# Performance work log

Hardware: AMD Instinct MI355X
Metric: run time of the kernel (lower is better)

## Reference

```python
"""Hybrid bidirectional encoder trunk with parallel head groups (Hymba-style).

Two consecutive layers are applied, with the same parameter arrays, to two request groups:
  x_prompt (BATCH, SEQ, D_MODEL), c_prompt (BATCH, D_MODEL)      -> y_prompt (BATCH, SEQ, D_MODEL)
  x_sample (DEC_BATCH, DEC_SEQ, D_MODEL), c_sample (DEC_BATCH, D_MODEL) -> y_sample (DEC_BATCH, DEC_SEQ, D_MODEL)
Each layer: adaLN-modulated RMSNorm -> one combined input projection whose columns are
partitioned among four parallel mixers (bidirectional chunked GLA, FNet Fourier mixing,
GQA with QK-RMSNorm and 2-D axial rotary, chunked gMLP spatial gating) plus a SiLU gate
path -> concat -> one output projection -> post RMSNorm -> gated residual add.
"""
import jax, jax.numpy as jnp
from jax import lax
import numpy as np

D_MODEL = 1024
BATCH = 4
SEQ = 4096
DEPTH = 2
DEC_BATCH = 2
DEC_SEQ = 8192

GRID_W = 64
A_HEADS = 4
A_DK = 32
A_DV = 64
A_W = A_HEADS * A_DV
A_KW = A_HEADS * A_DK
GLA_RANK = 16
GLA_GATE_NORM = 16.0
GLA_CHUNK = 64
B_GROUPS = 4
B_GC = 64
B_W = B_GROUPS * B_GC
C_HEADS = 8
C_KV = 2
C_HD = 64
C_W = C_HEADS * C_HD
C_KVW = C_KV * C_HD
Q_BLOCK = 128
ROPE_AXIS_DIM = C_HD // 2
ROPE_THETA = 10000.0
D_GROUPS = 4
D_GC = 64
D_W = D_GROUPS * D_GC
SGU_CHUNK = 128
D_MIX = A_W + B_W + C_W + D_W
IN_SPLITS = (A_KW, A_KW, A_W, 2 * GLA_RANK, B_W, C_W, C_KVW, C_KVW, D_W, D_W, D_MIX)
D_IN = 2 * A_KW + A_W + 2 * GLA_RANK + B_W + C_W + 2 * C_KVW + 2 * D_W + D_MIX
EPS = 1e-6


def rms_norm(x, g):
    xf = x.astype(jnp.float32)
    y = xf * lax.rsqrt(jnp.mean(xf * xf, axis=-1, keepdims=True) + EPS)
    return (y * g.astype(jnp.float32)).astype(x.dtype)


def gla_chunked(q, k, v, g, strict):
    """Chunked gated linear attention over positions (one direction).
    q, k, g: (B, N, H, dk); v: (B, N, H, dv); g = log forget gates (<= 0).
    o_t = sum_{s<=t (s<t if strict)} (q_t * prod_{r=s+1..t} a_r) . k_s  v_s
    """
    bsz, n, h, dk = q.shape
    dv = v.shape[-1]
    nc = n // GLA_CHUNK

    def chunks(t):
        return t.astype(jnp.float32).reshape(bsz, nc, GLA_CHUNK, h, t.shape[-1]).transpose(1, 0, 3, 2, 4)

    qc, kc, vc, gc = chunks(q), chunks(k), chunks(v), chunks(g)
    mask = jnp.tril(jnp.ones((GLA_CHUNK, GLA_CHUNK), dtype=bool), k=-1 if strict else 0)

    def step(state, inp):
        qi, ki, vi, gi = inp
        b = jnp.cumsum(gi, axis=-2)
        inter = jnp.einsum('bhtd,bhdv->bhtv', qi * jnp.exp(b), state)
        diff = b[:, :, :, None, :] - b[:, :, None, :, :]
        decay = jnp.exp(jnp.where(mask[:, :, None], diff, -jnp.inf))
        scores = jnp.einsum('bhtd,bhsd,bhtsd->bhts', qi, ki, decay)
        intra = jnp.einsum('bhts,bhsv->bhtv', scores, vi)
        b_last = b[:, :, -1:, :]
        state = jnp.exp(b_last[:, :, 0, :])[..., None] * state + jnp.einsum(
            'bhsd,bhsv->bhdv', ki * jnp.exp(b_last - b), vi)
        return state, inter + intra

    state0 = jnp.zeros((bsz, h, dk, dv), jnp.float32)
    _, out = lax.scan(step, state0, (qc, kc, vc, gc))
    return out.transpose(1, 0, 3, 2, 4).reshape(bsz, n, h, dv)


def gla_branch(q, k, v, lr, wg2_f, bg_f, wg2_b, bg_b, onorm_g):
    bsz, n, _ = q.shape
    q = q.reshape(bsz, n, A_HEADS, A_DK) * (A_DK ** -0.5)
    k = k.reshape(bsz, n, A_HEADS, A_DK)
    v = v.reshape(bsz, n, A_HEADS, A_DV)
    lr_f, lr_b = jnp.split(lr, 2, axis=-1)

    def log_gate(lr_d, w2, b2):
        logits = (lr_d @ w2 + b2).astype(jnp.float32)
        return (jax.nn.log_sigmoid(logits) / GLA_GATE_NORM).reshape(bsz, n, A_HEADS, A_DK)

    o_f = gla_chunked(q, k, v, log_gate(lr_f, wg2_f, bg_f), strict=False)
    flip = lambda t: jnp.flip(t, axis=1)
    o_b = flip(gla_chunked(flip(q), flip(k), flip(v), flip(log_gate(lr_b, wg2_b, bg_b)), strict=True))
    o = rms_norm(o_f + o_b, onorm_g)
    return o.reshape(bsz, n, A_W).astype(v.dtype)


def fnet_branch(u, fnet_w):
    bsz, n, _ = u.shape
    uf = u.astype(jnp.float32).reshape(bsz, n, B_GROUPS, B_GC)
    mixed = jnp.real(jnp.fft.fft2(uf, axes=(1, 3), norm="ortho"))
    return mixed.reshape(bsz, n, B_W).astype(u.dtype) @ fnet_w


def axial_rope_angles(n_tokens):
    rows = n_tokens // GRID_W
    row = jnp.repeat(jnp.arange(rows, dtype=jnp.float32), GRID_W)
    col = jnp.tile(jnp.arange(GRID_W, dtype=jnp.float32), rows)
    freqs = ROPE_THETA ** (-jnp.arange(0, ROPE_AXIS_DIM, 2, dtype=jnp.float32) / ROPE_AXIS_DIM)
    ang = jnp.concatenate([row[:, None] * freqs, col[:, None] * freqs], axis=-1)
    return jnp.cos(ang), jnp.sin(ang)


def apply_rope(x, cos, sin):
    xf = x.astype(jnp.float32).reshape(*x.shape[:-1], C_HD // 2, 2)
    x0, x1 = xf[..., 0], xf[..., 1]
    c = cos[None, :, None, :]
    s = sin[None, :, None, :]
    out = jnp.stack([x0 * c - x1 * s, x0 * s + x1 * c], axis=-1).reshape(x.shape)
    return out.astype(x.dtype)


def attention_branch(q, k, v, qn_g, kn_g):
    bsz, n, _ = q.shape
    nb = n // Q_BLOCK
    grp = C_HEADS // C_KV
    q = rms_norm(q.reshape(bsz, n, C_HEADS, C_HD), qn_g)
    k = rms_norm(k.reshape(bsz, n, C_KV, C_HD), kn_g)
    v = v.reshape(bsz, n, C_KV, C_HD)
    cos, sin = axial_rope_angles(n)
    q = apply_rope(q, cos, sin)
    k = apply_rope(k, cos, sin)
    qb = q.reshape(bsz, nb, Q_BLOCK, C_KV, grp, C_HD).transpose(1, 0, 3, 4, 2, 5)
    kt = k.transpose(0, 2, 1, 3)
    vt = v.transpose(0, 2, 1, 3)
    scale = C_HD ** -0.5

    def attend_block(qblk):
        s = jnp.einsum('bkgqd,bksd->bkgqs', qblk, kt).astype(jnp.float32) * scale
        p = jax.nn.softmax(s, axis=-1)
        return jnp.einsum('bkgqs,bksd->bkgqd', p.astype(vt.dtype), vt)

    o = lax.map(attend_block, qb)
    return o.transpose(1, 0, 4, 2, 3, 5).reshape(bsz, n, C_W)


def sgu_branch(u, v, norm_g, w_s, b_s):
    bsz, n, _ = u.shape
    nch = n // SGU_CHUNK
    vn = rms_norm(v, norm_g).reshape(bsz, nch, SGU_CHUNK, D_GROUPS, D_GC)
    mixed = jnp.einsum('gts,bnsgc->bntgc', w_s, vn) + b_s.T[None, None, :, :, None]
    return u * mixed.reshape(bsz, n, D_W)


def hybrid_layer(x, c, ada_w, ada_b, pre_g, post_g, w_in, gla_wg2_f, gla_bg_f, gla_wg2_b, gla_bg_b,
                 gla_onorm_g, fnet_w, q_norm_g, k_norm_g, sgu_norm_g, sgu_w, sgu_b, w_out):
    shift, scale, gate = jnp.split(jax.nn.silu(c) @ ada_w + ada_b, 3, axis=-1)
    h = rms_norm(x, pre_g) * (1 + scale[:, None, :]) + shift[:, None, :]
    proj = h @ w_in
    splits = [int(i) for i in np.cumsum(IN_SPLITS)[:-1]]
    a_q, a_k, a_v, a_lr, b_u, c_q, c_k, c_v, d_u, d_v, z = jnp.split(proj, splits, axis=-1)
    out_a = gla_branch(a_q, a_k, a_v, a_lr, gla_wg2_f, gla_bg_f, gla_wg2_b, gla_bg_b, gla_onorm_g)
    out_b = fnet_branch(b_u, fnet_w)
    out_c = attention_branch(c_q, c_k, c_v, q_norm_g, k_norm_g)
    out_d = sgu_branch(d_u, d_v, sgu_norm_g, sgu_w, sgu_b)
    mixed = jnp.concatenate([out_a, out_b, out_c, out_d], axis=-1) * jax.nn.silu(z)
    y = rms_norm(mixed @ w_out, post_g)
    return x + gate[:, None, :] * y


def setup_inputs(seed: int = 0) -> dict:
    key = jax.random.key(seed)
    ks = jax.random.split(key, 21)
    f32 = jnp.float32
    nrm = lambda k, shape, s: jax.random.normal(k, shape, f32) * s
    return {
        "x_prompt": nrm(ks[0], (BATCH, SEQ, D_MODEL), 1.0),
        "x_sample": nrm(ks[1], (DEC_BATCH, DEC_SEQ, D_MODEL), 1.0),
        "c_prompt": nrm(ks[2], (BATCH, D_MODEL), 1.0),
        "c_sample": nrm(ks[3], (DEC_BATCH, D_MODEL), 1.0),
        "ada_w": nrm(ks[4], (DEPTH, D_MODEL, 3 * D_MODEL), 0.5 * D_MODEL ** -0.5),
        "ada_b": nrm(ks[5], (DEPTH, 3 * D_MODEL), 0.02),
        "norm_pre_g": 1.0 + nrm(ks[6], (DEPTH, D_MODEL), 0.02),
        "norm_post_g": 1.0 + nrm(ks[7], (DEPTH, D_MODEL), 0.02),
        "w_in": nrm(ks[8], (DEPTH, D_MODEL, D_IN), D_MODEL ** -0.5),
        "gla_wg2_f": nrm(ks[9], (DEPTH, GLA_RANK, A_KW), GLA_RANK ** -0.5),
        "gla_bg_f": nrm(ks[10], (DEPTH, A_KW), 0.1),
        "gla_wg2_b": nrm(ks[11], (DEPTH, GLA_RANK, A_KW), GLA_RANK ** -0.5),
        "gla_bg_b": nrm(ks[12], (DEPTH, A_KW), 0.1),
        "gla_onorm_g": 1.0 + nrm(ks[13], (DEPTH, A_DV), 0.02),
        "fnet_w": nrm(ks[14], (DEPTH, B_W, B_W), B_W ** -0.5),
        "q_norm_g": 1.0 + nrm(ks[15], (DEPTH, C_HD), 0.02),
        "k_norm_g": 1.0 + nrm(ks[16], (DEPTH, C_HD), 0.02),
        "sgu_norm_g": 1.0 + nrm(ks[17], (DEPTH, D_W), 0.02),
        "sgu_w": nrm(ks[18], (DEPTH, D_GROUPS, SGU_CHUNK, SGU_CHUNK), SGU_CHUNK ** -0.5),
        "sgu_b": 1.0 + nrm(ks[19], (DEPTH, D_GROUPS, SGU_CHUNK), 0.02),
        "w_out": nrm(ks[20], (DEPTH, D_MIX, D_MODEL), D_MIX ** -0.5),
    }


def reference(x_prompt, x_sample, c_prompt, c_sample, ada_w, ada_b, norm_pre_g, norm_post_g, w_in,
              gla_wg2_f, gla_bg_f, gla_wg2_b, gla_bg_b, gla_onorm_g, fnet_w, q_norm_g, k_norm_g,
              sgu_norm_g, sgu_w, sgu_b, w_out):
    y_prompt = x_prompt
    y_sample = x_sample
    for l in range(DEPTH):
        layer_params = (ada_w[l], ada_b[l], norm_pre_g[l], norm_post_g[l], w_in[l],
                        gla_wg2_f[l], gla_bg_f[l], gla_wg2_b[l], gla_bg_b[l], gla_onorm_g[l],
                        fnet_w[l], q_norm_g[l], k_norm_g[l], sgu_norm_g[l], sgu_w[l], sgu_b[l], w_out[l])
        y_prompt = hybrid_layer(y_prompt, c_prompt, *layer_params)
        y_sample = hybrid_layer(y_sample, c_sample, *layer_params)
    return (y_prompt, y_sample)
```

## Files before the change

### kernel.hip

```cpp
#include <hip/hip_runtime.h>
#include <hip/hip_cooperative_groups.h>
#include <cstdio>
#include <cstdint>
namespace cg = cooperative_groups;
__device__ __forceinline__ int otid() { int t = threadIdx.x; asm volatile("" : "+v"(t)); return t; }
namespace pg8 {
#define PG8_LAS __attribute__((address_space(3)))
typedef unsigned short bf16_t;
typedef short bf16x8 __attribute__((ext_vector_type(8)));
typedef float f32x4 __attribute__((ext_vector_type(4)));
typedef unsigned u32x4 __attribute__((ext_vector_type(4)));
constexpr int BM = 256, BK = 64, HALF = 128, HTB = HALF * BK * 2  , STAGE_BYTES = 8 * HTB, NXCD = 8, WGM = 8;

__host__ __device__ __forceinline__ int lds_byte(int r, int c) { const int st = (r >> 4) * 2 + (c >> 5), rr = r & 15, cc = c & 31, ob = rr * 64 + cc * 2; return st * 1024 + (ob ^ (((ob >> 9) & 1) << 5)); }
__host__ __device__ __forceinline__ void stage_rc(int b, int& R, int& C) { const int st = b / 1024, sb = b % 1024, swz = sb ^ (((sb >> 9) & 1) << 5); R = (st >> 1) * 16 + swz / 64; C = (st & 1) * 32 + (swz % 64) / 2; }
__host__ __device__ __forceinline__ int perm32(int rho) { const int n = rho >> 4, i = rho & 15; return 8 * (i >> 2) + 4 * n + (i & 3); }

struct Unit { int pm, pn; };
struct Gemm { const bf16_t* A; const bf16_t* Bt; int M, N, K, lda, ldb; };

struct StaticOrder {
    int nM, nN, nwg, G, c;
    __host__ __device__ void init(int M, int N, int G_, int c_) { nM = M / BM; nN = N / BM; nwg = nM * nN; G = G_; c = c_; }
    __host__ __device__ bool next(int i, Unit& u) const {
// ... 396 lines not shown
constexpr float ATT_C2 = 0.125f * 1.4426950408889634f;

struct Params {
    const float *xp, *xs, *cp, *cs, *ada_w, *ada_b, *pre_g, *post_g, *w_in, *wg2f, *bgf, *wg2b, *bgb, *onorm_g, *fnet_w, *qn_g, *kn_g, *sgu_ng, *sgu_w, *sgu_b, *w_out;
    float* out; unsigned char* ws;
};
typedef const float* cfp;
struct Ctx { float* out; unsigned char* ws; LAS cfp* tab; };

DI float bf2f(u16 v) { return __uint_as_float((unsigned)v << 16); }
DI float bflo(unsigned w) { return __uint_as_float(w << 16); }
DI float bfhi(unsigned w) { return __uint_as_float(w & 0xffff0000u); }
DI unsigned f2bf(float f) { unsigned u = __float_as_uint(f); return (u + 0x7fffu + ((u >> 16) & 1u)) >> 16; }
DI unsigned pk2(float lo, float hi) { return f2bf(lo) | (f2bf(hi) << 16); }
DI float wave_sum(float v) {
#pragma unroll
    for (int o = 1; o < 64; o <<= 1) v += __shfl_xor(v, o);
    return v;
}
using pg8::silu_f;
DI float logsig(float x) { return fminf(x, 0.f) - log1pf(__expf(-fabsf(x))); }
DI void seq_info(int s, int& row0, int& N) { if (s < 4) { row0 = s * 4096; N = 4096; } else { row0 = 16384 + (s - 4) * 8192; N = 8192; } }
DI int row_seq(int r) { return r < 16384 ? (r >> 12) : 4 + ((r - 16384) >> 13); }
DI void unpack8(const v4u r, float (&f)[8]) { f[0] = bflo(r.x); f[1] = bfhi(r.x); f[2] = bflo(r.y); f[3] = bfhi(r.y); f[4] = bflo(r.z); f[5] = bfhi(r.z); f[6] = bflo(r.w); f[7] = bfhi(r.w); }
DI v4u pack8(const float (&f)[8]) { v4u r; r.x = pk2(f[0], f[1]); r.y = pk2(f[2], f[3]); r.z = pk2(f[4], f[5]); r.w = pk2(f[6], f[7]); return r; }
#define LDS_WAIT() asm volatile("s_waitcnt lgkmcnt(0)" ::: "memory")


typedef short bf16x8_t __attribute__((ext_vector_type(8)));
typedef float f32x4_t __attribute__((ext_vector_type(4)));
DI bf16x8_t ldfrag(const LAS u16* base, int pitch, int row0, int k0, int lane) { return *(const LAS bf16x8_t*)(base + (row0 + (lane & 15)) * pitch + k0 + 8 * (lane >> 4)); }
#define MFMA16(a, b, c) __builtin_amdgcn_mfma_f32_16x16x32_bf16((a), (b), (c), 0, 0, 0)
DI float wave_prefix(float g, int lane) {
#pragma unroll
    for (int o = 1; o < 64; o <<= 1) { const float t = __shfl_up(g, o); if (lane >= o) g += t; }
    return g; }
DI float wave_suffix(float g, int lane) {
#pragma unroll
    for (int o = 1; o < 64; o <<= 1) { const float t = __shfl_down(g, o); if (lane + o < 64) g += t; }
    return g; }
DI int win_src_col(int j) {
    if (j < 1280) return 2080 + j;
    if (j < 1792) return 800 + (j - 1280);
    if (j < 1920) return 1312 + (j - 1792);
    if (j < 2048) return 1440 + (j - 1920);
    const int q = j - 2048;
    if (q < 512) return q;
    if (q < 768) return -1;
    if (q < 1024) return 544 + (q - 768);
    if (q < 1280) return 1568 + (q - 1024);
    return 1824 + (q - 1280);
}
DI void transpose_item(const float* W, int ldw, int src_n0, int K, u16* WT, int dst_n0, int k0, LAS float* scr, int lane) {
#pragma unroll 8
    for (int i = 0; i < 32; ++i) { const int kk = 2 * i + (lane >> 5); scr[kk * 33 + (lane & 31)] = W[(size_t)(k0 + kk) * ldw + src_n0 + (lane & 31)]; }
    LDS_WAIT();
    const int c = lane & 7;
#pragma unroll
    for (int j = 0; j < 4; ++j) { const int n = (lane >> 3) + 8 * j; const LAS float* s = scr + (8 * c) * 33 + n;
        v4u o; o.x = pk2(s[0 * 33], s[1 * 33]); o.y = pk2(s[2 * 33], s[3 * 33]); o.z = pk2(s[4 * 33], s[5 * 33]); o.w = pk2(s[6 * 33], s[7 * 33]);
        *(v4u*)(WT + (size_t)(dst_n0 + n) * K + k0 + 8 * c) = o; }
    LDS_WAIT();
}
DI void phase0(const Ctx& p, LAS unsigned char* L) {
    const int tid = otid(), lane = tid & 63, wave = tid >> 6;
    const int gw = blockIdx.x * 8 + wave, NGW = gridDim.x * 8, gt = blockIdx.x * 512 + tid, NGT = gridDim.x * 512;
    LAS float* scr = (LAS float*)(L + wave * 16384);
    u16* WinT = (u16*)(p.ws + WS_WIN); u16* WoutT = (u16*)(p.ws + WS_WOUT); u16* WfT = (u16*)(p.ws + WS_WF); float* mod = (float*)(p.ws + WS_MOD);
    constexpr int I_IN = 16 * 112, I_OUT = 20 * 32, I_L = I_IN + I_OUT;
    for (int it = gw; it < 2 * I_L; it += NGW) {
        const int l = it / I_L; int r = it % I_L;
        if (r < I_IN) { const int kb = r / 112, nb = r % 112; const int src = win_src_col(nb * 32); if (src < 0) continue;
            transpose_item(p.tab[8] + (size_t)l * 1024 * 3360, 3360, src, 1024, WinT + (size_t)l * 3584 * 1024, nb * 32, kb * 64, scr, lane); }
        else { r -= I_IN; const int kb = r / 32, nb = r % 32;
            transpose_item(p.tab[20] + (size_t)l * 1280 * 1024, 1024, nb * 32, 1280, WoutT + (size_t)l * 1024 * 1280, nb * 32, kb * 64, scr, lane); }
    }
    for (int e = gt; e < 2 * 256 * 1024; e += NGT) { const int l = e >> 18, r = e & 262143, j = r >> 10, k = r & 1023, dirb = j >> 7, jj = j & 127;
        const float* wi = p.tab[8] + (size_t)l * 1024 * 3360 + (size_t)k * 3360 + 512 + dirb * 16;
        const float* w2 = (dirb ? p.tab[11] : p.tab[9]) + l * 16 * 128 + jj; float a = 0.f;
#pragma unroll
        for (int r2 = 0; r2 < 16; ++r2) a += wi[r2] * w2[r2 * 128];
        WinT[(size_t)l * 3584 * 1024 + (size_t)(2560 + j) * 1024 + k] = (u16)f2bf(a); }
    for (int e = gt; e < 2 * 256 * 512; e += NGT) { const int l = e >> 17, r = e & 131071, n = r >> 9, kk = r & 511, im = kk >> 8, g = (kk & 255) >> 6, c = kk & 63;
        const float* fw = p.tab[14] + (size_t)l * 65536 + (size_t)(g * 64) * 256 + n; float a = 0.f;
        for (int j = 0; j < 64; ++j) { const float ang = (float)((j * c) & 63) * (1.f / 32.f); const float t = im ? sinpif(ang) : cospif(ang); a += t * fw[j * 256]; }
        WfT[(size_t)l * 131072 + n * 512 + kk] = (u16)f2bf(a * 0.125f); }
    { u16* dft = (u16*)(p.ws + WS_DFT);
        for (int e = gt; e < 4096; e += NGT) { const int k = e >> 6, n = e & 63; const float a = (float)((k * n) & 63) * (1.f / 32.f); dft[e] = (u16)f2bf(cospif(a)); dft[4096 + e] = (u16)f2bf(sinpif(a)); }
        for (int e = gt; e < 16384; e += NGT) { const int k = e >> 7, n = e & 127; const float a = (float)((k * n) & 127) * (1.f / 64.f); dft[8192 + e] = (u16)f2bf(cospif(a)); dft[8192 + 16384 + e] = (u16)f2bf(sinpif(a)); } }
    __syncthreads();
    LAS float* sc = (LAS float*)L; LAS float* red = sc + 6144;
    for (int e = tid; e < 6144; e += 512) { const int s = e >> 10, k = e & 1023; const float c = s < 4 ? p.tab[2][s * 1024 + k] : p.tab[3][(s - 4) * 1024 + k]; sc[e] = c / (1.f + expf(-c)); }
    __syncthreads();
    for (int item = blockIdx.x; item < 96; item += gridDim.x) {
        const int l = item / 48, jb = item % 48, j = jb * 64 + lane, kg = wave;
        float acc[6] = {0.f, 0.f, 0.f, 0.f, 0.f, 0.f};
        const float* aw = p.tab[4] + (size_t)l * 1024 * 3072 + j;
        for (int k = kg * 128; k < kg * 128 + 128; ++k) { const float w = aw[(size_t)k * 3072];
#pragma unroll
            for (int s = 0; s < 6; ++s) acc[s] += sc[s * 1024 + k] * w; }
#pragma unroll
        for (int s = 0; s < 6; ++s) red[(kg * 6 + s) * 64 + lane] = acc[s];
        __syncthreads();
        if (tid < 384) { const int s = tid >> 6; float a = p.tab[5][l * 3072 + jb * 64 + lane];
#pragma unroll
            for (int k8 = 0; k8 < 8; ++k8) a += red[(k8 * 6 + s) * 64 + lane];
            mod[(size_t)(l * 6 + s) * 3072 + jb * 64 + lane] = a; }
        __syncthreads();
    }
}

DI void add_branch(v4f (&v)[4], const u16* urow, const float* gate, const float* pg, int lane) {
    v4f u[4]; float ss = 0.f;
#pragma unroll
    for (int j = 0; j < 4; ++j) { const v2u r = *(const v2u*)(urow + 256 * j + 4 * lane); u[j] = (v4f){bflo(r.x), bfhi(r.x), bflo(r.y), bfhi(r.y)};
        ss += (u[j].x * u[j].x + u[j].y * u[j].y) + (u[j].z * u[j].z + u[j].w * u[j].w); }
    const float rstd = 1.f / sqrtf(wave_sum(ss) * (1.f / 1024.f) + EPSN);
#pragma unroll
    for (int j = 0; j < 4; ++j) { const v4f g = *(const v4f*)(gate + 256 * j + 4 * lane), q = *(const v4f*)(pg + 256 * j + 4 * lane); v[j] += g * (u[j] * rstd * q); }
}
DI void phaseA(const Ctx& p, int l) {
    const int tid = otid(), lane = tid & 63, wave = tid >> 6, gw = blockIdx.x * 8 + wave, NGW = gridDim.x * 8;
    const float* mod = (const float*)(p.ws + WS_MOD); const u16* U0 = (const u16*)(p.ws + WS_U0); u16* HB = (u16*)(p.ws + WS_HB);
    for (int row = gw; row < T_TOK; row += NGW) {
        const int s = row_seq(row);
        const float* xr = row < 16384 ? p.tab[0] + (size_t)row * 1024 : p.tab[1] + (size_t)(row - 16384) * 1024;
        v4f v[4];
#pragma unroll
        for (int j = 0; j < 4; ++j) v[j] = *(const v4f*)(xr + 256 * j + 4 * lane);
        if (l >= 1) add_branch(v, U0 + (size_t)row * 1024, mod + (size_t)(0 * 6 + s) * 3072 + 2048, p.tab[7], lane);
        if (l == 2) { add_branch(v, HB + (size_t)row * 1024, mod + (size_t)(1 * 6 + s) * 3072 + 2048, p.tab[7] + 1024, lane);
            float* o = p.out + (size_t)row * 1024;
#pragma unroll
            for (int j = 0; j < 4; ++j) *(v4f*)(o + 256 * j + 4 * lane) = v[j];
            continue; }
        float ss = 0.f;
#pragma unroll
        for (int j = 0; j < 4; ++j) ss += (v[j].x * v[j].x + v[j].y * v[j].y) + (v[j].z * v[j].z + v[j].w * v[j].w);
        const float rstd = 1.f / sqrtf(wave_sum(ss) * (1.f / 1024.f) + EPSN);
        const float* md = mod + (size_t)(l * 6 + s) * 3072;
#pragma unroll
        for (int j = 0; j < 4; ++j) { const int col = 256 * j + 4 * lane;
            const v4f sh = *(const v4f*)(md + col), scl = *(const v4f*)(md + 1024 + col), g = *(const v4f*)(p.tab[6] + l * 1024 + col);
            const v4f h = v[j] * rstd * g * (scl + 1.f) + sh;
            v2u o; o.x = pk2(h.x, h.y); o.y = pk2(h.z, h.w); *(v2u*)(HB + (size_t)row * 1024 + col) = o; }
    }
}

DI void qk_prep(const Ctx& p, int l) {
    const int tid = otid(), lane = tid & 63, wave = tid >> 6, gw = blockIdx.x * 8 + wave, NGW = gridDim.x * 8;
    u16* P1 = (u16*)p.out; const int i = lane & 31; unsigned* KC = (unsigned*)(p.ws + WS_HB + HB_KC); unsigned* VC = (unsigned*)(p.ws + WS_HB + HB_VC);
    const float freq = exp2f(-(float)(i & 15) * (13.287712379549449f / 16.f));
    const float gq0 = p.tab[15][l * 64 + 2 * i], gq1 = p.tab[15][l * 64 + 2 * i + 1], gk0 = p.tab[16][l * 64 + 2 * i], gk1 = p.tab[16][l * 64 + 2 * i + 1];
    for (int rowb = gw * 2; rowb < T_TOK; rowb += NGW * 2) {
        unsigned wv[2][6];
#pragma unroll
        for (int r = 0; r < 2; ++r) { const unsigned* ptr = (const unsigned*)(P1 + (size_t)(rowb + r) * P1P + P1_Q);
#pragma unroll
            for (int it = 0; it < 6; ++it) wv[r][it] = ptr[it * 64 + lane]; }
#pragma unroll
        for (int r = 0; r < 2; ++r) { const int row = rowb + r;
            const int s = row_seq(row); int row0, N; seq_info(s, row0, N); const int pos = row - row0;
            const float coord = (i < 16) ? (float)(pos >> 6) : (float)(pos & 63);
            float sn, cs; sincosf(coord * freq, &sn, &cs);
            unsigned* ptr = (unsigned*)(P1 + (size_t)row * P1P + P1_Q);
            const size_t cidx = ((size_t)row0 * 2 + (size_t)(lane >> 5) * N + pos) * 32 + i;
#pragma unroll
            for (int it = 0; it < 5; ++it) { const bool isq = it < 4;
                const unsigned w = wv[r][it]; const float x0 = bflo(w), x1 = bfhi(w);
                float ss = x0 * x0 + x1 * x1;
#pragma unroll
                for (int o = 1; o < 32; o <<= 1) ss += __shfl_xor(ss, o);
                const float rstd = 1.f / sqrtf(ss * (1.f / 64.f) + EPSN);
                const float y0 = x0 * rstd * (isq ? gq0 : gk0), y1 = x1 * rstd * (isq ? gq1 : gk1);
                float o0 = y0 * cs - y1 * sn, o1 = y0 * sn + y1 * cs;
                if (isq) { ptr[it * 64 + lane] = pk2(o0 * ATT_C2, o1 * ATT_C2); } else { KC[cidx] = pk2(o0, o1); } }
            VC[cidx] = wv[r][5]; }
    }
}
DI void gla_local_item(const Ctx& p, int l, int item, LAS float* F) {
    const int tid = otid(), lane = tid & 63, w = tid >> 6; const int gc = item >> 2, h = item & 3; const size_t rb = (size_t)gc * 64;
    const u16* P2 = (const u16*)(p.ws + WS_P2);
    LAS float* Gf = F; LAS float* Gb = Gf + 2112; LAS float* Kx = Gb + 2112; LAS u16* KDT = (LAS u16*)(Kx + 2112); LAS u16* VT = KDT + 2 * 32 * 72;
    { const int t2 = tid & 255, i = t2 >> 2, c = t2 & 3; const u16* r = P2 + (rb + i) * P2P + h * 32 + c * 8; float f[8];
        if (tid < 256) { unpack8(*(const v4u*)(r + P2_AK), f);
#pragma unroll
            for (int q = 0; q < 8; ++q) Kx[i * 33 + c * 8 + q] = f[q];
            unpack8(*(const v4u*)(r + P2_GF), f);
#pragma unroll
            for (int q = 0; q < 8; ++q) Gf[i * 33 + c * 8 + q] = f[q]; }
        else { unpack8(*(const v4u*)(r + P2_GB), f);
#pragma unroll
            for (int q = 0; q < 8; ++q) Gb[i * 33 + c * 8 + q] = f[q]; } }
    { const int i = tid >> 3, c = tid & 7; const v4u raw = *(const v4u*)(P2 + (rb + i) * P2P + P2_AV + h * 64 + c * 8);
        const unsigned ww[4] = {raw.x, raw.y, raw.z, raw.w};
#pragma unroll
        for (int q = 0; q < 4; ++q) { VT[(c * 8 + 2 * q) * 72 + i] = (u16)(ww[q] & 0xffffu); VT[(c * 8 + 2 * q + 1) * 72 + i] = (u16)(ww[q] >> 16); } }
    __syncthreads();
    u16* GS = (u16*)(p.ws + WS_HB + HB_GS); float* DEC = (float*)(p.ws + WS_DEC); const size_t slot = (size_t)(gc * 4 + h) * 2;
    { const int dir = w >> 2; const float* bias = p.tab[dir ? 12 : 10] + l * 128 + h * 32; const LAS float* G = dir ? Gb : Gf;
#pragma unroll
        for (int c = 0; c < 8; ++c) { const int d = (w & 3) * 8 + c;
            float g = logsig(G[lane * 33 + d] + bias[d]) * (1.f / 16.f);
            g = dir ? wave_suffix(g, lane) : wave_prefix(g, lane);
            const float bl = __shfl(g, dir ? 0 : 63);
            KDT[(dir * 32 + d) * 72 + lane] = (u16)f2bf(Kx[lane * 33 + d] * __expf(bl - g));
            if (lane == 0) DEC[(slot + dir) * 32 + d] = __expf(bl); } }
    __syncthreads();
    { const int dir = w >> 2, mt = (w >> 1) & 1;
#pragma unroll
        for (int q = 0; q < 2; ++q) { const int nt = (w & 1) * 2 + q; f32x4_t acc = {0.f, 0.f, 0.f, 0.f};
#pragma unroll
            for (int ks = 0; ks < 2; ++ks) acc = MFMA16(ldfrag(KDT + dir * 32 * 72, 72, mt * 16, ks * 32, lane), ldfrag(VT, 72, nt * 16, ks * 32, lane), acc);
#pragma unroll
            for (int j = 0; j < 4; ++j) GS[(slot + dir) * 2048 + (mt * 16 + 4 * (lane >> 4) + j) * 64 + nt * 16 + (lane & 15)] = (u16)f2bf(acc[j]); } }
    __syncthreads();
}
DI void sgu_item(const Ctx& p, int l, int item, LAS float* F) {
    const int tid = otid(), lane = tid & 63, w = tid >> 6; const int ch = item >> 2, g = item & 3; const size_t rb = (size_t)ch * 128;
    const u16* P2 = (const u16*)(p.ws + WS_P2); u16* P1 = (u16*)p.out;
    LAS float* OUTF = F; LAS u16* WB = (LAS u16*)(F + 128 * 65); LAS u16* VNT = WB + 128 * 136;
    { const int row = tid >> 2, qt = tid & 3; const u16* dv = P2 + (rb + row) * P2P + P2_DV; float ss = 0.f; float f[8];
#pragma unroll
        for (int c = 0; c < 8; ++c) { unpack8(*(const v4u*)(dv + qt * 64 + c * 8), f);
#pragma unroll
            for (int q = 0; q < 8; ++q) ss += f[q] * f[q]; }
        ss += __shfl_xor(ss, 1); ss += __shfl_xor(ss, 2);
        const float rstd = 1.f / sqrtf(ss * (1.f / 256.f) + EPSN); const float* ng = p.tab[17] + l * 256 + g * 64 + qt * 16;
#pragma unroll
        for (int c = 0; c < 2; ++c) { unpack8(*(const v4u*)(dv + g * 64 + qt * 16 + c * 8), f);
#pragma unroll
            for (int q = 0; q < 8; ++q) VNT[(qt * 16 + c * 8 + q) * 136 + row] = (u16)f2bf(f[q] * rstd * ng[c * 8 + q]); } }
    { const float* wsrc = p.tab[18] + (size_t)(l * 4 + g) * 16384;
#pragma unroll
        for (int r = 0; r < 8; ++r) { const int idx = tid + r * 512, t = idx >> 5, s4 = (idx & 31) * 4; const v4f v = *(const v4f*)(wsrc + idx * 4);
            v2u o; o.x = pk2(v.x, v.y); o.y = pk2(v.z, v.w); *(LAS v2u*)(WB + t * 136 + s4) = o; } }
    __syncthreads();
    {
#pragma unroll
        for (int nt = 0; nt < 4; ++nt) { f32x4_t acc = {0.f, 0.f, 0.f, 0.f};
#pragma unroll
            for (int ks = 0; ks < 4; ++ks) acc = MFMA16(ldfrag(WB, 136, w * 16, ks * 32, lane), ldfrag(VNT, 136, nt * 16, ks * 32, lane), acc);
#pragma unroll
            for (int j = 0; j < 4; ++j) OUTF[(w * 16 + 4 * (lane >> 4) + j) * 65 + nt * 16 + (lane & 15)] = acc[j]; } }
    __syncthreads();
#pragma unroll
    for (int r = 0; r < 2; ++r) { const int task = tid + r * 512, t = task >> 3, c8 = (task & 7) * 8; float acc[8];
#pragma unroll
        for (int e = 0; e < 8; ++e) acc[e] = OUTF[t * 65 + c8 + e];
        const float bias = p.tab[19][(l * 4 + g) * 128 + t];
        float uu[8], zz[8]; unpack8(*(const v4u*)(P2 + (rb + t) * P2P + P2_DU + g * 64 + c8), uu);
        u16* mz = P1 + (rb + t) * P1P + 1024 + g * 64 + c8; unpack8(*(const v4u*)mz, zz);
#pragma unroll
        for (int e = 0; e < 8; ++e) acc[e] = (acc[e] + bias) * uu[e] * silu_f(zz[e]);
        *(v4u*)mz = pack8(acc); }
    __syncthreads();
}
template <int N1> DI void fnet1_body(const Ctx& p, int row0, int N, int n2, int cb, LAS float* F) {
    constexpr int PN = N1 + 8, MT = N1 / 16, NTW = MT;
    const int tid = otid(), lane = tid & 63, w = tid >> 6;
// ... 33 lines not shown
}
DI void fnet1_item(const Ctx& p, int item, LAS float* F) {
    const int s = item >> 7, r = item & 127, n2 = r >> 1, cb = r & 1; int row0, N; seq_info(s, row0, N);
    if (N == 4096) fnet1_body<64>(p, row0, N, n2, cb, F); else fnet1_body<128>(p, row0, N, n2, cb, F);
}
DI void fnet2_item(const Ctx& p, int item, LAS float* F) {
    const int tid = otid(), lane = tid & 63, w = tid >> 6; int s, k1; if (item < 256) { s = item >> 6; k1 = item & 63; } else { s = 4 + ((item - 256) >> 7); k1 = (item - 256) & 127; }
    int row0, N; seq_info(s, row0, N); const int N1 = N >> 6;
    u16* P2 = (u16*)(p.ws + WS_P2); const u16* TP = (const u16*)(p.ws + WS_HB + HB_TP); const u16* Cg = (const u16*)(p.ws + WS_DFT); const u16* Sg = Cg + 4096;
    LAS u16* BT = (LAS u16*)F; LAS u16* A1 = BT + 256 * 136; LAS u16* A2 = A1 + 64 * 136; LAS u16* OUT = BT;
#pragma unroll
    for (int r = 0; r < 8; ++r) { const int idx = tid + r * 512, n2 = idx >> 6, c = idx & 63; const v4u raw = *(const v4u*)(TP + (size_t)(row0 + k1 * 64 + n2) * 512 + c * 8);
        const unsigned ww[4] = {raw.x, raw.y, raw.z, raw.w}; const int col0 = (c & 31) * 8, kk = (c >> 5) * 64 + n2;
#pragma unroll
        for (int q = 0; q < 4; ++q) { BT[(col0 + 2 * q) * 136 + kk] = (u16)(ww[q] & 0xffffu); BT[(col0 + 2 * q + 1) * 136 + kk] = (u16)(ww[q] >> 16); } }
    { const int k2 = tid >> 3, c8 = (tid & 7) * 8; const v4u c = *(const v4u*)(Cg + k2 * 64 + c8), sv = *(const v4u*)(Sg + k2 * 64 + c8); const v4u ns = sv ^ (v4u){0x80008000u, 0x80008000u, 0x80008000u, 0x80008000u};
        *(LAS v4u*)(A1 + k2 * 136 + c8) = c; *(LAS v4u*)(A1 + k2 * 136 + 64 + c8) = sv; *(LAS v4u*)(A2 + k2 * 136 + c8) = ns; *(LAS v4u*)(A2 + k2 * 136 + 64 + c8) = c; }
    __syncthreads();
    f32x4_t acc[16]; const LAS u16* Aw = (w < 4) ? A1 : A2; const int mt = w & 3;
#pragma unroll
    for (int nt = 0; nt < 16; ++nt) { acc[nt] = (f32x4_t){0.f, 0.f, 0.f, 0.f};
#pragma unroll
        for (int ks = 0; ks < 4; ++ks) acc[nt] = MFMA16(ldfrag(Aw, 136, mt * 16, ks * 32, lane), ldfrag(BT, 136, nt * 16, ks * 32, lane), acc[nt]); }
    __syncthreads();
#pragma unroll
    for (int nt = 0; nt < 16; ++nt)
#pragma unroll
        for (int j = 0; j < 4; ++j) OUT[(mt * 16 + 4 * (lane >> 4) + j) * 512 + (w >> 2) * 256 + nt * 16 + (lane & 15)] = (u16)f2bf(acc[nt][j] * 0.125f);
    __syncthreads();
#pragma unroll
    for (int r = 0; r < 8; ++r) { const int idx = tid + r * 512, k2 = idx >> 6, c = idx & 63; const v4u v = *(const LAS v4u*)(OUT + k2 * 512 + c * 8);
        *(v4u*)(P2 + (size_t)(row0 + k1 + N1 * k2) * P2P + P2_U + c * 8) = v; }
    __syncthreads();
}
DI void gla_scan_item(const Ctx& p, int item) {
    const int tid = otid(); const int chain = item >> 2, e = (item & 3) * 512 + tid; const int s = chain >> 3, h = (chain >> 1) & 3, dir = chain & 1;
    int row0, N; seq_info(s, row0, N); const int NC = N >> 6, gc0 = row0 >> 6, d = e >> 6;
    u16* GS = (u16*)(p.ws + WS_HB + HB_GS); const float* DEC = (const float*)(p.ws + WS_DEC);
    float S = 0.f;
    for (int st = 0; st < NC; st += 32) { u16 tmp[32]; float dc[32];
#pragma unroll
        for (int u = 0; u < 32; ++u) { const int c = dir ? NC - 1 - (st + u) : st + u; const size_t slot = (size_t)((gc0 + c) * 4 + h) * 2 + dir; tmp[u] = GS[slot * 2048 + e]; dc[u] = DEC[slot * 32 + d]; }
#pragma unroll
        for (int u = 0; u < 32; ++u) { const int c = dir ? NC - 1 - (st + u) : st + u; const size_t slot = (size_t)((gc0 + c) * 4 + h) * 2 + dir; GS[slot * 2048 + e] = (u16)f2bf(S); S = dc[u] * S + bf2f(tmp[u]); } }
}
DI void gla_out_item(const Ctx& p, int l, int item, LAS float* F) {
    const int tid = otid(), lane = tid & 63, w = tid >> 6; const int gc = item >> 2, h = item & 3; const size_t rb = (size_t)gc * 64;
    const u16* P2 = (const u16*)(p.ws + WS_P2); u16* P1 = (u16*)p.out;
    LAS float* Gf = F; LAS float* Gb = Gf + 2112; LAS float* Qx = Gb + 2112; LAS float* Kx = Qx + 2112; LAS float* O = Kx + 2112;
    LAS u16* QF = (LAS u16*)(O + 64 * 65); LAS u16* KF = QF + 64 * 40; LAS u16* QB = KF + 64 * 40; LAS u16* KB = QB + 64 * 40;
    LAS u16* VT = KB + 64 * 40; LAS u16* SC = VT + 64 * 72; LAS u16* SFT = SC + 64 * 72; LAS u16* SBT = SFT + 64 * 40;
    const u16* GS = (const u16*)(p.ws + WS_HB + HB_GS); const size_t slot = (size_t)(gc * 4 + h) * 2;
    { const int t2 = tid & 255, i = t2 >> 2, c = t2 & 3; const u16* r = P2 + (rb + i) * P2P + h * 32 + c * 8; float f[8];
        LAS float* d0 = (tid < 256) ? Qx : Kx; LAS float* d1 = (tid < 256) ? Gf : Gb;
        unpack8(*(const v4u*)(r + ((tid < 256) ? P2_AQ : P2_AK)), f);
#pragma unroll
        for (int q = 0; q < 8; ++q) d0[i * 33 + c * 8 + q] = f[q];
        unpack8(*(const v4u*)(r + ((tid < 256) ? P2_GF : P2_GB)), f);
#pragma unroll
        for (int q = 0; q < 8; ++q) d1[i * 33 + c * 8 + q] = f[q]; }
    { const int i = tid >> 3, c = tid & 7; const v4u raw = *(const v4u*)(P2 + (rb + i) * P2P + P2_AV + h * 64 + c * 8);
        const unsigned ww[4] = {raw.x, raw.y, raw.z, raw.w};
#pragma unroll
        for (int q = 0; q < 4; ++q) { VT[(c * 8 + 2 * q) * 72 + i] = (u16)(ww[q] & 0xffffu); VT[(c * 8 + 2 * q + 1) * 72 + i] = (u16)(ww[q] >> 16); } }
    { const int e4 = tid * 4, d = e4 >> 6, v = e4 & 63; const v2u a = *(const v2u*)(GS + slot * 2048 + e4), b = *(const v2u*)(GS + (slot + 1) * 2048 + e4);
        SFT[(v + 0) * 40 + d] = (u16)(a.x & 0xffffu); SFT[(v + 1) * 40 + d] = (u16)(a.x >> 16); SFT[(v + 2) * 40 + d] = (u16)(a.y & 0xffffu); SFT[(v + 3) * 40 + d] = (u16)(a.y >> 16);
        SBT[(v + 0) * 40 + d] = (u16)(b.x & 0xffffu); SBT[(v + 1) * 40 + d] = (u16)(b.x >> 16); SBT[(v + 2) * 40 + d] = (u16)(b.y & 0xffffu); SBT[(v + 3) * 40 + d] = (u16)(b.y >> 16); }
    __syncthreads();
    { const int dir = w >> 2; const float* bias = p.tab[dir ? 12 : 10] + l * 128 + h * 32; const LAS float* G = dir ? Gb : Gf; LAS u16* QT = dir ? QB : QF; LAS u16* KT = dir ? KB : KF;
#pragma unroll
        for (int c = 0; c < 8; ++c) { const int d = (w & 3) * 8 + c;
            float g = logsig(G[lane * 33 + d] + bias[d]) * (1.f / 16.f);
            g = dir ? wave_suffix(g, lane) : wave_prefix(g, lane);
            QT[lane * 40 + d] = (u16)f2bf(Qx[lane * 33 + d] * 0.17677669529663687f * __expf(g));
            KT[lane * 40 + d] = (u16)f2bf(Kx[lane * 33 + d] * __expf(-g)); } }
    __syncthreads();
#pragma unroll
    for (int q = 0; q < 2; ++q) { const int id = 2 * w + q, ti = id >> 2, si = id & 3; const f32x4_t z4 = {0.f, 0.f, 0.f, 0.f}; f32x4_t acc;
        if (si < ti) acc = MFMA16(ldfrag(QF, 40, ti * 16, 0, lane), ldfrag(KF, 40, si * 16, 0, lane), z4);
        else if (si > ti) acc = MFMA16(ldfrag(QB, 40, ti * 16, 0, lane), ldfrag(KB, 40, si * 16, 0, lane), z4);
        else { const f32x4_t af = MFMA16(ldfrag(QF, 40, ti * 16, 0, lane), ldfrag(KF, 40, si * 16, 0, lane), z4), ab = MFMA16(ldfrag(QB, 40, ti * 16, 0, lane), ldfrag(KB, 40, si * 16, 0, lane), z4);
#pragma unroll
            for (int j = 0; j < 4; ++j) acc[j] = ((lane & 15) <= 4 * (lane >> 4) + j) ? af[j] : ab[j]; }
#pragma unroll
        for (int j = 0; j < 4; ++j) SC[(ti * 16 + 4 * (lane >> 4) + j) * 72 + si * 16 + (lane & 15)] = (u16)f2bf(acc[j]); }
    __syncthreads();
#pragma unroll
    for (int q = 0; q < 2; ++q) { const int id = 2 * w + q, ti = id >> 2, vi = id & 3; f32x4_t acc = {0.f, 0.f, 0.f, 0.f};
        acc = MFMA16(ldfrag(SC, 72, ti * 16, 0, lane), ldfrag(VT, 72, vi * 16, 0, lane), acc);
        acc = MFMA16(ldfrag(SC, 72, ti * 16, 32, lane), ldfrag(VT, 72, vi * 16, 32, lane), acc);
        acc = MFMA16(ldfrag(QF, 40, ti * 16, 0, lane), ldfrag(SFT, 40, vi * 16, 0, lane), acc);
        acc = MFMA16(ldfrag(QB, 40, ti * 16, 0, lane), ldfrag(SBT, 40, vi * 16, 0, lane), acc);
#pragma unroll
        for (int j = 0; j < 4; ++j) O[(ti * 16 + 4 * (lane >> 4) + j) * 65 + vi * 16 + (lane & 15)] = acc[j]; }
    __syncthreads();
    { const int t = tid >> 3, v8 = (tid & 7) * 8; float acc[8]; float ss = 0.f;
#pragma unroll
        for (int e = 0; e < 8; ++e) { acc[e] = O[t * 65 + v8 + e]; ss += acc[e] * acc[e]; }
        ss += __shfl_xor(ss, 1); ss += __shfl_xor(ss, 2); ss += __shfl_xor(ss, 4);
        const float rstd = 1.f / sqrtf(ss * (1.f / 64.f) + EPSN);
        u16* mz = P1 + (rb + t) * P1P + h * 64 + v8; float zz[8]; unpack8(*(const v4u*)mz, zz);
#pragma unroll
        for (int e = 0; e < 8; ++e) acc[e] = acc[e] * rstd * p.tab[13][l * 64 + v8 + e] * silu_f(zz[e]);
        *(v4u*)mz = pack8(acc); }
    __syncthreads();
}
#define XB_TMO      128
#define XB_XCNT(j)  (256  + 64 * (j))
#define XB_XSUB(j)  (1280 + 64 * (j))
#define XB_XGEN(j)  (2304 + 64 * (j))
#define XB_TOP      3328
#define XB_TOPGEN   3392
#define XCD_BAR_WORDS 3456
#define XB_SPIN_CAP (1u << 18)

__device__ __forceinline__ unsigned xb_ld(unsigned* p)              { return __hip_atomic_load(p, __ATOMIC_RELAXED, __HIP_MEMORY_SCOPE_AGENT); }
__device__ __forceinline__ unsigned xb_add(unsigned* p, unsigned v) { return __hip_atomic_fetch_add(p, v, __ATOMIC_RELAXED, __HIP_MEMORY_SCOPE_AGENT); }
__device__ __forceinline__ unsigned xb_xcc_id() { return (unsigned)__builtin_amdgcn_s_getreg((3 << 11) | 20) & 0xFu; }
#define XB_SPIN(cond, bar) do { unsigned _sp = 0; while (cond) { __builtin_amdgcn_s_sleep(1); \
    if ((++_sp & 255u) == 0u) { if (xb_ld(&(bar)[XB_TMO])) break; if (_sp > XB_SPIN_CAP) { atomicAdd(&(bar)[XB_TMO], 1u); break; } } } } while (0)

struct XcdBarrier {
    unsigned* bar; unsigned x;
    volatile LAS unsigned* st;
};

__device__ __forceinline__ XcdBarrier xcd_barrier_post(unsigned* bar, volatile LAS unsigned* st) {
    XcdBarrier b; b.bar = bar; b.x = xb_xcc_id(); b.st = st;
// ... 100 lines not shown
#if PH & 128
            for (int it = bid; it < 512; it += G) fnet2_item(p, it, F);
#endif
            __syncthreads();
#ifndef SKIP_ATTN
            for (int u = ((G & 7) == 0 ? (bid & 7) * (G >> 3) + (bid >> 3) : bid); u < 1024; u += G) {
                int s, h, qb;
                if (u < 512) { s = u >> 7; const int r = u & 127; h = r >> 4; qb = r & 15; } else { const int u2 = u - 512; s = 4 + (u2 >> 8); const int r = u2 & 255; h = r >> 5; qb = r & 31; }
                int row0, N; seq_info(s, row0, N);
                const attn_body::bf16* Pb = (const attn_body::bf16*)P1;
                const attn_body::bf16* KCb = (const attn_body::bf16*)(p.ws + WS_HB + HB_KC) + ((size_t)row0 * 2 + (size_t)(h >> 2) * N) * 64;
                const attn_body::bf16* VCb = (const attn_body::bf16*)(p.ws + WS_HB + HB_VC) + ((size_t)row0 * 2 + (size_t)(h >> 2) * N) * 64;
                attn_body::attn_unit<8>(Pb + (size_t)(row0 + qb * 256) * P1P + P1_Q + h * 64, KCb, VCb,
                                        (attn_body::bf16*)P1 + (size_t)(row0 + qb * 256) * P1P + 512 + h * 64, N >> 6, (char*)lds);
            }
#endif
        } else if (ph == 4) {
#if PH & 256
            for (int it = bid; it < 2048; it += G) gla_out_item(p, l, it, F);
#endif
            g.A = P2 + P2_U; g.Bt = (const u16*)(p.ws + WS_WF) + (size_t)l * 131072; g.N = 256; g.K = 512; g.lda = P2P; g.ldb = 512;
            E.mode = 2; E.O1 = P1; E.ld1 = P1P; E.col_off = 256; do_gemm = true;
        } else {
            g.A = P1; g.Bt = (const u16*)(p.ws + WS_WOUT) + (size_t)l * 1024 * 1280; g.N = 1024; g.K = 1280; g.lda = P1P; g.ldb = 1280;
            E.mode = 1; E.O1 = (l == 0) ? U0 : HB; E.ld1 = 1024; do_gemm = true;
        }
#if GM
        if (do_gemm) { pg8::StaticOrder S; S.init(T_TOK, g.N, G, bid); pg8::gemm_phase<pg8::EpiX, pg8::StaticOrder, PG8_ALIGN, PG8_SP2>(L, g, S, E); }
#endif
        xcd_barrier(xbar);
    }
#if PH & 2
    phaseA(p, 2);
#endif
}

extern "C" void kernel_launch(void* const* d_in, const int* in_sizes, int n_in, void* d_out, int out_size, void* d_ws, size_t ws_size, hipStream_t stream) {
    static int grid = 0;
    if (grid == 0) {
        if (n_in != 21 || out_size != T_TOK * 1024 || ws_size < WS_END) { fprintf(stderr, "kernel_launch: unexpected sizes n_in %d out %d ws %zu\n", n_in, out_size, ws_size); grid = -1; return; }
        int dev = 0, cus = 0, per_cu = 0;
        (void)hipGetDevice(&dev); (void)hipDeviceGetAttribute(&cus, hipDeviceAttributeMultiprocessorCount, dev);
        if (hipFuncSetAttribute((const void*)fwd_kernel, hipFuncAttributeMaxDynamicSharedMemorySize, LDS_BYTES) != hipSuccess) { fprintf(stderr, "kernel_launch: hipFuncSetAttribute failed\n"); grid = -1; return; }
        if (hipOccupancyMaxActiveBlocksPerMultiprocessor(&per_cu, (const void*)fwd_kernel, 512, LDS_BYTES) != hipSuccess || per_cu < 1) { fprintf(stderr, "kernel_launch: occupancy query gave %d\n", per_cu); per_cu = 1; }
        (void)hipGetLastError();
        grid = cus * 1;
        fprintf(stderr, "kernel_launch: grid %d (per_cu %d) ws %zu\n", grid, per_cu, ws_size);
    }
    if (grid < 0) return;
    Params p{};
    const float** pp = (const float**)&p;
    for (int i = 0; i < 21; ++i) pp[i] = (const float*)d_in[i];
    p.out = (float*)d_out; p.ws = (unsigned char*)d_ws;
    if (hipMemsetAsync((char*)d_ws + WS_BAR, 0, BAR_BYTES, stream) != hipSuccess) { fprintf(stderr, "kernel_launch: memset failed\n"); return; }
    void* args[] = {&p};
    hipError_t e = hipLaunchCooperativeKernel((const void*)fwd_kernel, dim3(grid), dim3(512), args, LDS_BYTES, stream);
    if (e != hipSuccess) fprintf(stderr, "cooperative launch failed: %s (grid %d)\n", hipGetErrorString(e), grid);
}
```

Baseline: 2.498 ms.

## Speed up weight preprocessing and GLA gate cumsum in fused kernel

Several independent changes. Weight transposes now batch their global loads into registers before writing LDS. The low-rank gate-weight product reuses a 16-float row across 16 outputs. FNet DFT folding reads cos/sin values from an LDS table instead of calling trig functions in the inner loop. The adaLN modulation GEMV is split across waves with atomicAdd into a buffer zeroed by memset, replacing block-level reductions and barriers. In both GLA item routines, logsigmoid is applied during staging and the prefix/suffix sums are done by one wave scanning columns serially in registers, replacing per-wave shuffle scans. This adds register pressure and serialises the scan onto a single wave.

```diff
diff --git a/kernel.hip b/kernel.hip
--- a/kernel.hip
+++ b/kernel.hip
@@ -472,8 +472,11 @@
     return 1824 + (q - 1280);
 }
 DI void transpose_item(const float* W, int ldw, int src_n0, int K, u16* WT, int dst_n0, int k0, LAS float* scr, int lane) {
-#pragma unroll 8
-    for (int i = 0; i < 32; ++i) { const int kk = 2 * i + (lane >> 5); scr[kk * 33 + (lane & 31)] = W[(size_t)(k0 + kk) * ldw + src_n0 + (lane & 31)]; }
+    float tv[32];
+#pragma unroll
+    for (int i = 0; i < 32; ++i) tv[i] = W[(size_t)(k0 + 2 * i + (lane >> 5)) * ldw + src_n0 + (lane & 31)];
+#pragma unroll
+    for (int i = 0; i < 32; ++i) scr[(2 * i + (lane >> 5)) * 33 + (lane & 31)] = tv[i];
     LDS_WAIT();
     const int c = lane & 7;
 #pragma unroll
@@ -495,38 +498,43 @@
         else { r -= I_IN; const int kb = r / 32, nb = r % 32;
             transpose_item(p.tab[20] + (size_t)l * 1280 * 1024, 1024, nb * 32, 1280, WoutT + (size_t)l * 1024 * 1280, nb * 32, kb * 64, scr, lane); }
     }
-    for (int e = gt; e < 2 * 256 * 1024; e += NGT) { const int l = e >> 18, r = e & 262143, j = r >> 10, k = r & 1023, dirb = j >> 7, jj = j & 127;
-        const float* wi = p.tab[8] + (size_t)l * 1024 * 3360 + (size_t)k * 3360 + 512 + dirb * 16;
-        const float* w2 = (dirb ? p.tab[11] : p.tab[9]) + l * 16 * 128 + jj; float a = 0.f;
-#pragma unroll
-        for (int r2 = 0; r2 < 16; ++r2) a += wi[r2] * w2[r2 * 128];
-        WinT[(size_t)l * 3584 * 1024 + (size_t)(2560 + j) * 1024 + k] = (u16)f2bf(a); }
-    for (int e = gt; e < 2 * 256 * 512; e += NGT) { const int l = e >> 17, r = e & 131071, n = r >> 9, kk = r & 511, im = kk >> 8, g = (kk & 255) >> 6, c = kk & 63;
-        const float* fw = p.tab[14] + (size_t)l * 65536 + (size_t)(g * 64) * 256 + n; float a = 0.f;
-        for (int j = 0; j < 64; ++j) { const float ang = (float)((j * c) & 63) * (1.f / 32.f); const float t = im ? sinpif(ang) : cospif(ang); a += t * fw[j * 256]; }
-        WfT[(size_t)l * 131072 + n * 512 + kk] = (u16)f2bf(a * 0.125f); }
+    for (int e = gt; e < 2 * 16 * 1024; e += NGT) { const int l = e >> 14, r = e & 16383, jg = r >> 10, k = r & 1023, dirb = jg >> 3, jj0 = (jg & 7) * 16;
+        const float* wi = p.tab[8] + (size_t)l * 1024 * 3360 + (size_t)k * 3360 + 512 + dirb * 16; float wv[16];
+#pragma unroll
+        for (int r2 = 0; r2 < 16; ++r2) wv[r2] = wi[r2];
+        const float* w2 = (dirb ? p.tab[11] : p.tab[9]) + l * 16 * 128 + jj0;
+        for (int q = 0; q < 16; ++q) { float a = 0.f;
+#pragma unroll
+            for (int r2 = 0; r2 < 16; ++r2) a += wv[r2] * w2[r2 * 128 + q];
+            WinT[(size_t)l * 3584 * 1024 + (size_t)(2560 + dirb * 128 + jj0 + q) * 1024 + k] = (u16)f2bf(a); } }
+    { LAS float* trig = (LAS float*)(L + 126976);
+        if (tid < 64) { trig[tid] = cospif((float)tid * (1.f / 32.f)); trig[64 + tid] = sinpif((float)tid * (1.f / 32.f)); }
+        __syncthreads();
+        for (int e = gt; e < 2 * 256 * 512; e += NGT) { const int l = e >> 17, r = e & 131071, n = r >> 9, kk = r & 511, im = kk >> 8, g = (kk & 255) >> 6, c = kk & 63;
+            const float* fw = p.tab[14] + (size_t)l * 65536 + (size_t)(g * 64) * 256 + n; const LAS float* tb = trig + im * 64; float a = 0.f;
+#pragma unroll 8
+            for (int j2 = 0; j2 < 64; ++j2) a += tb[(j2 * c) & 63] * fw[j2 * 256];
+            WfT[(size_t)l * 131072 + n * 512 + kk] = (u16)f2bf(a * 0.125f); } }
     { u16* dft = (u16*)(p.ws + WS_DFT);
         for (int e = gt; e < 4096; e += NGT) { const int k = e >> 6, n = e & 63; const float a = (float)((k * n) & 63) * (1.f / 32.f); dft[e] = (u16)f2bf(cospif(a)); dft[4096 + e] = (u16)f2bf(sinpif(a)); }
         for (int e = gt; e < 16384; e += NGT) { const int k = e >> 7, n = e & 127; const float a = (float)((k * n) & 127) * (1.f / 64.f); dft[8192 + e] = (u16)f2bf(cospif(a)); dft[8192 + 16384 + e] = (u16)f2bf(sinpif(a)); } }
     __syncthreads();
-    LAS float* sc = (LAS float*)L; LAS float* red = sc + 6144;
+    LAS float* sc = (LAS float*)L;
     for (int e = tid; e < 6144; e += 512) { const int s = e >> 10, k = e & 1023; const float c = s < 4 ? p.tab[2][s * 1024 + k] : p.tab[3][(s - 4) * 1024 + k]; sc[e] = c / (1.f + expf(-c)); }
     __syncthreads();
-    for (int item = blockIdx.x; item < 96; item += gridDim.x) {
-        const int l = item / 48, jb = item % 48, j = jb * 64 + lane, kg = wave;
+    for (int unit = gw; unit < 768; unit += NGW) {
+        const int ks = unit & 7, jb = (unit >> 3) % 48, l = unit / 384, j = jb * 64 + lane;
         float acc[6] = {0.f, 0.f, 0.f, 0.f, 0.f, 0.f};
-        const float* aw = p.tab[4] + (size_t)l * 1024 * 3072 + j;
-        for (int k = kg * 128; k < kg * 128 + 128; ++k) { const float w = aw[(size_t)k * 3072];
-#pragma unroll
-            for (int s = 0; s < 6; ++s) acc[s] += sc[s * 1024 + k] * w; }
-#pragma unroll
-        for (int s = 0; s < 6; ++s) red[(kg * 6 + s) * 64 + lane] = acc[s];
-        __syncthreads();
-        if (tid < 384) { const int s = tid >> 6; float a = p.tab[5][l * 3072 + jb * 64 + lane];
-#pragma unroll
-            for (int k8 = 0; k8 < 8; ++k8) a += red[(k8 * 6 + s) * 64 + lane];
-            mod[(size_t)(l * 6 + s) * 3072 + jb * 64 + lane] = a; }
-        __syncthreads();
+        const float* aw = p.tab[4] + (size_t)l * 1024 * 3072 + (size_t)(ks * 128) * 3072 + j;
+#pragma unroll 16
+        for (int k = 0; k < 128; ++k) { const float w = aw[(size_t)k * 3072];
+#pragma unroll
+            for (int s = 0; s < 6; ++s) acc[s] += sc[s * 1024 + ks * 128 + k] * w; }
+        if (ks == 0) { const float b = p.tab[5][l * 3072 + j];
+#pragma unroll
+            for (int s = 0; s < 6; ++s) acc[s] += b; }
+#pragma unroll
+        for (int s = 0; s < 6; ++s) atomicAdd(mod + (size_t)(l * 6 + s) * 3072 + j, acc[s]);
     }
 }
 
@@ -598,34 +606,45 @@
             VC[cidx] = wv[r][5]; }
     }
 }
+DI void gla_scan_cols(LAS float* Gf, LAS float* Gb, int lane) {
+    LAS float* G = (lane >> 5) ? Gb : Gf; const int d = lane & 31; float v[64];
+#pragma unroll
+    for (int i = 0; i < 64; ++i) v[i] = G[i * 33 + d];
+    if (lane >> 5) {
+#pragma unroll
+        for (int i = 62; i >= 0; --i) v[i] += v[i + 1];
+    } else {
+#pragma unroll
+        for (int i = 1; i < 64; ++i) v[i] += v[i - 1];
+    }
+#pragma unroll
+    for (int i = 0; i < 64; ++i) G[i * 33 + d] = v[i];
+}
 DI void gla_local_item(const Ctx& p, int l, int item, LAS float* F) {
     const int tid = otid(), lane = tid & 63, w = tid >> 6; const int gc = item >> 2, h = item & 3; const size_t rb = (size_t)gc * 64;
     const u16* P2 = (const u16*)(p.ws + WS_P2);
     LAS float* Gf = F; LAS float* Gb = Gf + 2112; LAS float* Kx = Gb + 2112; LAS u16* KDT = (LAS u16*)(Kx + 2112); LAS u16* VT = KDT + 2 * 32 * 72;
     { const int t2 = tid & 255, i = t2 >> 2, c = t2 & 3; const u16* r = P2 + (rb + i) * P2P + h * 32 + c * 8; float f[8];
-        if (tid < 256) { unpack8(*(const v4u*)(r + P2_AK), f);
-#pragma unroll
-            for (int q = 0; q < 8; ++q) Kx[i * 33 + c * 8 + q] = f[q];
-            unpack8(*(const v4u*)(r + P2_GF), f);
-#pragma unroll
-            for (int q = 0; q < 8; ++q) Gf[i * 33 + c * 8 + q] = f[q]; }
-        else { unpack8(*(const v4u*)(r + P2_GB), f);
-#pragma unroll
-            for (int q = 0; q < 8; ++q) Gb[i * 33 + c * 8 + q] = f[q]; } }
+        const int dirb = tid >> 8; const float* bias = p.tab[dirb ? 12 : 10] + l * 128 + h * 32 + c * 8; LAS float* G = dirb ? Gb : Gf;
+        unpack8(*(const v4u*)(r + (dirb ? P2_GB : P2_GF)), f);
+#pragma unroll
+        for (int q = 0; q < 8; ++q) G[i * 33 + c * 8 + q] = logsig(f[q] + bias[q]) * (1.f / 16.f);
+        if (!dirb) { unpack8(*(const v4u*)(r + P2_AK), f);
+#pragma unroll
+            for (int q = 0; q < 8; ++q) Kx[i * 33 + c * 8 + q] = f[q]; } }
     { const int i = tid >> 3, c = tid & 7; const v4u raw = *(const v4u*)(P2 + (rb + i) * P2P + P2_AV + h * 64 + c * 8);
         const unsigned ww[4] = {raw.x, raw.y, raw.z, raw.w};
 #pragma unroll
         for (int q = 0; q < 4; ++q) { VT[(c * 8 + 2 * q) * 72 + i] = (u16)(ww[q] & 0xffffu); VT[(c * 8 + 2 * q + 1) * 72 + i] = (u16)(ww[q] >> 16); } }
     __syncthreads();
+    if (w == 0) gla_scan_cols(Gf, Gb, lane);
+    __syncthreads();
     u16* GS = (u16*)(p.ws + WS_HB + HB_GS); float* DEC = (float*)(p.ws + WS_DEC); const size_t slot = (size_t)(gc * 4 + h) * 2;
-    { const int dir = w >> 2; const float* bias = p.tab[dir ? 12 : 10] + l * 128 + h * 32; const LAS float* G = dir ? Gb : Gf;
-#pragma unroll
-        for (int c = 0; c < 8; ++c) { const int d = (w & 3) * 8 + c;
-            float g = logsig(G[lane * 33 + d] + bias[d]) * (1.f / 16.f);
-            g = dir ? wave_suffix(g, lane) : wave_prefix(g, lane);
-            const float bl = __shfl(g, dir ? 0 : 63);
-            KDT[(dir * 32 + d) * 72 + lane] = (u16)f2bf(Kx[lane * 33 + d] * __expf(bl - g));
-            if (lane == 0) DEC[(slot + dir) * 32 + d] = __expf(bl); } }
+#pragma unroll
+    for (int r = 0; r < 8; ++r) { const int e = tid + r * 512, i = e & 63, d = (e >> 6) & 31, dir = e >> 11; const LAS float* G = dir ? Gb : Gf;
+        const float bl = G[(dir ? 0 : 63) * 33 + d];
+        KDT[(dir * 32 + d) * 72 + i] = (u16)f2bf(Kx[i * 33 + d] * __expf(bl - G[i * 33 + d])); }
+    if (tid < 64) { const int dir = tid >> 5, d = tid & 31; DEC[(slot + dir) * 32 + d] = __expf((dir ? Gb : Gf)[(dir ? 0 : 63) * 33 + d]); }
     __syncthreads();
     { const int dir = w >> 2, mt = (w >> 1) & 1;
 #pragma unroll
@@ -765,13 +784,13 @@
     LAS u16* VT = KB + 64 * 40; LAS u16* SC = VT + 64 * 72; LAS u16* SFT = SC + 64 * 72; LAS u16* SBT = SFT + 64 * 40;
     const u16* GS = (const u16*)(p.ws + WS_HB + HB_GS); const size_t slot = (size_t)(gc * 4 + h) * 2;
     { const int t2 = tid & 255, i = t2 >> 2, c = t2 & 3; const u16* r = P2 + (rb + i) * P2P + h * 32 + c * 8; float f[8];
-        LAS float* d0 = (tid < 256) ? Qx : Kx; LAS float* d1 = (tid < 256) ? Gf : Gb;
-        unpack8(*(const v4u*)(r + ((tid < 256) ? P2_AQ : P2_AK)), f);
+        const int dirb = tid >> 8; LAS float* d0 = dirb ? Kx : Qx; LAS float* d1 = dirb ? Gb : Gf; const float* bias = p.tab[dirb ? 12 : 10] + l * 128 + h * 32 + c * 8;
+        unpack8(*(const v4u*)(r + (dirb ? P2_AK : P2_AQ)), f);
 #pragma unroll
         for (int q = 0; q < 8; ++q) d0[i * 33 + c * 8 + q] = f[q];
-        unpack8(*(const v4u*)(r + ((tid < 256) ? P2_GF : P2_GB)), f);
-#pragma unroll
-        for (int q = 0; q < 8; ++q) d1[i * 33 + c * 8 + q] = f[q]; }
+        unpack8(*(const v4u*)(r + (dirb ? P2_GB : P2_GF)), f);
+#pragma unroll
+        for (int q = 0; q < 8; ++q) d1[i * 33 + c * 8 + q] = logsig(f[q] + bias[q]) * (1.f / 16.f); }
     { const int i = tid >> 3, c = tid & 7; const v4u raw = *(const v4u*)(P2 + (rb + i) * P2P + P2_AV + h * 64 + c * 8);
         const unsigned ww[4] = {raw.x, raw.y, raw.z, raw.w};
 #pragma unroll
@@ -780,13 +799,11 @@
         SFT[(v + 0) * 40 + d] = (u16)(a.x & 0xffffu); SFT[(v + 1) * 40 + d] = (u16)(a.x >> 16); SFT[(v + 2) * 40 + d] = (u16)(a.y & 0xffffu); SFT[(v + 3) * 40 + d] = (u16)(a.y >> 16);
         SBT[(v + 0) * 40 + d] = (u16)(b.x & 0xffffu); SBT[(v + 1) * 40 + d] = (u16)(b.x >> 16); SBT[(v + 2) * 40 + d] = (u16)(b.y & 0xffffu); SBT[(v + 3) * 40 + d] = (u16)(b.y >> 16); }
     __syncthreads();
-    { const int dir = w >> 2; const float* bias = p.tab[dir ? 12 : 10] + l * 128 + h * 32; const LAS float* G = dir ? Gb : Gf; LAS u16* QT = dir ? QB : QF; LAS u16* KT = dir ? KB : KF;
-#pragma unroll
-        for (int c = 0; c < 8; ++c) { const int d = (w & 3) * 8 + c;
-            float g = logsig(G[lane * 33 + d] + bias[d]) * (1.f / 16.f);
-            g = dir ? wave_suffix(g, lane) : wave_prefix(g, lane);
-            QT[lane * 40 + d] = (u16)f2bf(Qx[lane * 33 + d] * 0.17677669529663687f * __expf(g));
-            KT[lane * 40 + d] = (u16)f2bf(Kx[lane * 33 + d] * __expf(-g)); } }
+    if (w == 0) gla_scan_cols(Gf, Gb, lane);
+    __syncthreads();
+#pragma unroll
+    for (int r = 0; r < 4; ++r) { const int e = tid + r * 512, i = e & 63, d = e >> 6, a = i * 33 + d; const float q = Qx[a] * 0.17677669529663687f, k = Kx[a], bf = Gf[a], bb = Gb[a];
+        QF[i * 40 + d] = (u16)f2bf(q * __expf(bf)); KF[i * 40 + d] = (u16)f2bf(k * __expf(-bf)); QB[i * 40 + d] = (u16)f2bf(q * __expf(bb)); KB[i * 40 + d] = (u16)f2bf(k * __expf(-bb)); }
     __syncthreads();
 #pragma unroll
     for (int q = 0; q < 2; ++q) { const int id = 2 * w + q, ti = id >> 2, si = id & 3; const f32x4_t z4 = {0.f, 0.f, 0.f, 0.f}; f32x4_t acc;
@@ -993,6 +1010,7 @@
     const float** pp = (const float**)&p;
     for (int i = 0; i < 21; ++i) pp[i] = (const float*)d_in[i];
     p.out = (float*)d_out; p.ws = (unsigned char*)d_ws;
+    if (hipMemsetAsync((char*)d_ws + WS_MOD, 0, 2 * 6 * 3072 * sizeof(float), stream) != hipSuccess) { fprintf(stderr, "kernel_launch: memset failed\n"); return; }
     if (hipMemsetAsync((char*)d_ws + WS_BAR, 0, BAR_BYTES, stream) != hipSuccess) { fprintf(stderr, "kernel_launch: memset failed\n"); return; }
     void* args[] = {&p};
     hipError_t e = hipLaunchCooperativeKernel((const void*)fwd_kernel, dim3(grid), dim3(512), args, LDS_BYTES, stream);
```

After: 2.352 ms. 1.06x faster.
